# Performance work log

Measured on AMD Instinct MI355X. Metric: run time of the kernel, lower is better.

The kernel has to match this reference:

```python
import math
import jax, jax.numpy as jnp
from jax import lax
import numpy as np

D_MODEL = 2048
BATCH = 4
SEQ = 2048
DEPTH = 4

MEM_LEN = 256
A_HEAD_DIM = 128
A_HEADS = D_MODEL // 256
A_KV_HEADS = A_HEADS // 4
A_GROUP = A_HEADS // A_KV_HEADS
WINDOW = 128
BLOCK = 128
N_BUCKETS = 32
MAX_DISTANCE = 128
B_HEADS = D_MODEL // 512
B_KEY_DIM = 64
B_VAL_DIM = 128
GATE_RANK = 16
GATE_TAU = 16.0
GLA_CHUNK = 16
C_WIDTH = D_MODEL // 4
C_BLOCKS = 4
C_BLOCK_DIM = C_WIDTH // C_BLOCKS
CONV_WIDTH = 4
CONV_LEFT = 2
LRU_C = 8.0
X_HEADS = 4
X_HEAD_DIM = D_MODEL // X_HEADS
D_FF = 4 * D_MODEL
EPS = 1e-6
NEG_INF = -1e30

A_Q = A_HEADS * A_HEAD_DIM
A_KV = A_KV_HEADS * A_HEAD_DIM
B_QK = B_HEADS * B_KEY_DIM
B_V = B_HEADS * B_VAL_DIM
SPLIT_SIZES = (A_Q, A_KV, A_KV, B_QK, B_QK, B_V, B_V, GATE_RANK, GATE_RANK, C_WIDTH, C_WIDTH)
D_IN = sum(SPLIT_SIZES)
D_MIX = A_Q + B_V + C_WIDTH


def rmsnorm(x, g):
    xf = x.astype(jnp.float32)
    y = xf * lax.rsqrt(jnp.mean(jnp.square(xf), axis=-1, keepdims=True) + EPS)
    return (y * g.astype(jnp.float32)).astype(x.dtype)


def t5_bucket(rel):
    nb = N_BUCKETS // 2
    max_exact = nb // 2
    ret = jnp.where(rel > 0, nb, 0)
    n = jnp.abs(rel)
    nf = jnp.maximum(n, 1).astype(jnp.float32)
    large = max_exact + (jnp.log(nf / max_exact) / math.log(MAX_DISTANCE / max_exact)
                         * (nb - max_exact)).astype(jnp.int32)
    large = jnp.minimum(large, nb - 1)
    return ret + jnp.where(n < max_exact, n, large)


def windowed_gqa(q, k, v, rel_table, sink):
    bsz, seq = q.shape[:2]
    nblk = seq // BLOCK
    qb = q.reshape(bsz, nblk, BLOCK, A_KV_HEADS, A_GROUP, A_HEAD_DIM)

    def band(t):
        tp = jnp.pad(t, ((0, 0), (BLOCK, BLOCK), (0, 0), (0, 0)))
        tp = tp.reshape(bsz, nblk + 2, BLOCK, A_KV_HEADS, A_HEAD_DIM)
        return jnp.concatenate([tp[:, :-2], tp[:, 1:-1], tp[:, 2:]], axis=2)

    kb, vb = band(k), band(v)
    s = jnp.einsum('bnqhgd,bnkhd->bnhgqk', qb, kb).astype(jnp.float32) * (A_HEAD_DIM ** -0.5)
    qi = jnp.arange(BLOCK)[:, None]
    kj = jnp.arange(3 * BLOCK)[None, :]
    rel = kj - BLOCK - qi
    bias = rel_table.astype(jnp.float32)[t5_bucket(rel)]
    bias = jnp.transpose(bias, (2, 0, 1)).reshape(A_KV_HEADS, A_GROUP, BLOCK, 3 * BLOCK)
    kpos = jnp.arange(nblk)[:, None] * BLOCK + jnp.arange(3 * BLOCK)[None, :] - BLOCK
    valid = (jnp.abs(rel) <= WINDOW)[None] & ((kpos >= 0) & (kpos < seq))[:, None, :]
    s = jnp.where(valid[None, :, None, None], s + bias, NEG_INF)
    sink_col = jnp.broadcast_to(sink.astype(jnp.float32).reshape(A_KV_HEADS, A_GROUP, 1, 1),
                                s.shape[:-1] + (1,))
    p = jax.nn.softmax(jnp.concatenate([s, sink_col], axis=-1), axis=-1)[..., :-1]
    o = jnp.einsum('bnhgqk,bnkhd->bnqhgd', p.astype(v.dtype), vb)
    return o.reshape(bsz, seq, A_Q)


def gla_chunked(q, k, v, log_a, inclusive):
    bsz, nh, seq, dk = q.shape
    dv = v.shape[-1]
    nc = seq // GLA_CHUNK
    q = q.reshape(bsz, nh, nc, GLA_CHUNK, dk)
    k = k.reshape(bsz, nh, nc, GLA_CHUNK, dk)
    log_a = log_a.reshape(bsz, nh, nc, GLA_CHUNK, dk)
    v = v.reshape(bsz, nh, nc, GLA_CHUNK, dv)
    b = jnp.cumsum(log_a, axis=3)
    idx = jnp.arange(GLA_CHUNK)
    mask = (idx[:, None] >= idx[None, :]) if inclusive else (idx[:, None] > idx[None, :])
    m3 = mask[:, :, None]
    diff = b[:, :, :, :, None, :] - b[:, :, :, None, :, :]
    decay = jnp.where(m3, jnp.exp(jnp.where(m3, diff, 0.0)), 0.0)
    attn = jnp.einsum('bhnid,bhnjd,bhnijd->bhnij', q, k, decay)
    o = jnp.einsum('bhnij,bhnjd->bhnid', attn, v)
    b_last = b[:, :, :, -1, :]
    u = jnp.einsum('bhncd,bhnce->bhnde', k * jnp.exp(b_last[:, :, :, None, :] - b), v)

    def step(state, xs):
        dec, un = xs
        return dec[..., None] * state + un, state

    s0 = jnp.zeros((bsz, nh, dk, dv), jnp.float32)
    _, s_prev = lax.scan(step, s0, (jnp.moveaxis(jnp.exp(b_last), 2, 0), jnp.moveaxis(u, 2, 0)))
    s_prev = jnp.moveaxis(s_prev, 0, 2)
    o = o + jnp.einsum('bhncd,bhnde->bhnce', q * jnp.exp(b), s_prev)
    return o.reshape(bsz, nh, seq, dv)


def gla_mixer(q, k, v, g, zf, zb, w2f, b2f, w2b, b2b, gn):
    bsz, seq = q.shape[:2]
    f32 = jnp.float32

    def heads(t, d):
        return t.astype(f32).reshape(bsz, seq, B_HEADS, d).transpose(0, 2, 1, 3)

    qh = heads(q, B_KEY_DIM) * (B_KEY_DIM ** -0.5)
    kh = heads(k, B_KEY_DIM)
    vh = heads(v, B_VAL_DIM)
    la_f = heads(jax.nn.log_sigmoid(zf.astype(f32) @ w2f.astype(f32) + b2f.astype(f32)) / GATE_TAU, B_KEY_DIM)
    la_b = heads(jax.nn.log_sigmoid(zb.astype(f32) @ w2b.astype(f32) + b2b.astype(f32)) / GATE_TAU, B_KEY_DIM)
    o_f = gla_chunked(qh, kh, vh, la_f, True)
    flip = lambda t: jnp.flip(t, axis=2)
    o_b = flip(gla_chunked(flip(qh), flip(kh), flip(vh), flip(la_b), False))
    o = o_f + o_b
    o = o * lax.rsqrt(jnp.mean(jnp.square(o), axis=-1, keepdims=True) + EPS)
    o = o.transpose(0, 2, 1, 3).reshape(bsz, seq, B_V) * gn.astype(f32)
    return (o * jax.nn.silu(g.astype(f32))).astype(q.dtype)


def linear_scan(a, u, reverse):
    def combine(l, r):
        return (l[0] * r[0], r[0] * l[1] + r[1])
    _, h = lax.associative_scan(combine, (a, u), reverse=reverse, axis=1)
    return h


def rglru_mixer(xc, y, conv_w, conv_b, w_a, b_a, w_x, b_x, lam):
    bsz, seq, _ = xc.shape
    f32 = jnp.float32
    xp = jnp.pad(xc, ((0, 0), (CONV_LEFT, CONV_WIDTH - 1 - CONV_LEFT), (0, 0)))
    xconv = sum(xp[:, j:j + seq] * conv_w[j] for j in range(CONV_WIDTH)) + conv_b
    xf = xconv.astype(f32)
    xblk = xf.reshape(bsz, seq, C_BLOCKS, C_BLOCK_DIM)
    r = jax.nn.sigmoid(jnp.einsum('btgi,sgij->sbtgj', xblk, w_a.astype(f32)).reshape(2, bsz, seq, C_WIDTH)
                       + b_a.astype(f32)[:, None, None])
    i = jax.nn.sigmoid(jnp.einsum('btgi,sgij->sbtgj', xblk, w_x.astype(f32)).reshape(2, bsz, seq, C_WIDTH)
                       + b_x.astype(f32)[:, None, None])
    log_a = -LRU_C * r * jax.nn.softplus(-lam.astype(f32))[:, None, None]
    a = jnp.exp(log_a)
    u = jnp.sqrt(-jnp.expm1(2.0 * log_a)) * (i * xf[None])
    h = linear_scan(a[0], u[0], False) + linear_scan(a[1], u[1], True)
    return (h * jax.nn.gelu(y.astype(f32))).astype(xc.dtype)


def cross_attention(xn, memn, wq, wk, wv, wo):
    bsz, seq, _ = xn.shape
    mlen = memn.shape[1]
    q = (xn @ wq).reshape(bsz, seq, X_HEADS, X_HEAD_DIM)
    k = (memn @ wk).reshape(bsz, mlen, X_HEADS, X_HEAD_DIM)
    v = (memn @ wv).reshape(bsz, mlen, X_HEADS, X_HEAD_DIM)
    s = jnp.einsum('bthd,bmhd->bhtm', q, k).astype(jnp.float32) * (X_HEAD_DIM ** -0.5)
    p = jax.nn.softmax(s, axis=-1)
    o = jnp.einsum('bhtm,bmhd->bthd', p.astype(v.dtype), v).reshape(bsz, seq, D_MODEL)
    return o @ wo


def setup_inputs(seed: int = 0) -> dict:
    key = jax.random.key(seed)
    ks = jax.random.split(key, 32)
    f32 = jnp.float32
    L = DEPTH

    def nrm(k, shape, scale):
        return jax.random.normal(k, shape, f32) * scale

    def gain(k, shape):
        return 1.0 + 0.05 * jax.random.normal(k, shape, f32)

    a_init = jax.random.uniform(ks[17], (L, 2, C_WIDTH), f32, 0.9, 0.999) ** (1.0 / LRU_C)
    lru_lambda = jnp.log(a_init) - jnp.log1p(-a_init)
    return {
        'x': nrm(ks[0], (BATCH, SEQ, D_MODEL), 1.0),
        'mem': nrm(ks[1], (BATCH, MEM_LEN, D_MODEL), 1.0),
        'rel_bias': nrm(ks[2], (N_BUCKETS, A_HEADS), 0.5),
        'w_in': nrm(ks[3], (L, D_MODEL, D_IN), D_MODEL ** -0.5),
        'w_out': nrm(ks[4], (L, D_MIX, D_MODEL), D_MIX ** -0.5),
        'attn_sink': nrm(ks[5], (L, A_HEADS), 0.5),
        'gla_w2_f': nrm(ks[6], (L, GATE_RANK, B_QK), GATE_RANK ** -0.5),
        'gla_b2_f': nrm(ks[7], (L, B_QK), 0.1),
        'gla_w2_b': nrm(ks[8], (L, GATE_RANK, B_QK), GATE_RANK ** -0.5),
        'gla_b2_b': nrm(ks[9], (L, B_QK), 0.1),
        'gla_norm': gain(ks[10], (L, B_V)),
        'conv_w': nrm(ks[11], (L, CONV_WIDTH, C_WIDTH), CONV_WIDTH ** -0.5),
        'conv_b': nrm(ks[12], (L, C_WIDTH), 0.02),
        'lru_wa': nrm(ks[13], (L, 2, C_BLOCKS, C_BLOCK_DIM, C_BLOCK_DIM), C_BLOCK_DIM ** -0.5),
        'lru_ba': nrm(ks[14], (L, 2, C_WIDTH), 0.1),
        'lru_wx': nrm(ks[15], (L, 2, C_BLOCKS, C_BLOCK_DIM, C_BLOCK_DIM), C_BLOCK_DIM ** -0.5),
        'lru_bx': nrm(ks[16], (L, 2, C_WIDTH), 0.1),
        'lru_lambda': lru_lambda,
        'xq': nrm(ks[18], (L, D_MODEL, D_MODEL), D_MODEL ** -0.5),
        'xk': nrm(ks[19], (L, D_MODEL, D_MODEL), D_MODEL ** -0.5),
        'xv': nrm(ks[20], (L, D_MODEL, D_MODEL), D_MODEL ** -0.5),
        'xo': nrm(ks[21], (L, D_MODEL, D_MODEL), D_MODEL ** -0.5),
        'w_up': nrm(ks[22], (L, D_MODEL, D_FF), D_MODEL ** -0.5),
        'w_down': nrm(ks[23], (L, D_FF, D_MODEL), D_FF ** -0.5),
        'norm_mix_pre': gain(ks[24], (L, D_MODEL)),
        'norm_mix_post': gain(ks[25], (L, D_MODEL)),
        'norm_mem': gain(ks[26], (L, D_MODEL)),
        'norm_x_pre': gain(ks[27], (L, D_MODEL)),
        'norm_x_post': gain(ks[28], (L, D_MODEL)),
        'norm_ff_pre': gain(ks[29], (L, D_MODEL)),
        'norm_ff_post': gain(ks[30], (L, D_MODEL)),
    }


def reference(x, mem, rel_bias, w_in, w_out, attn_sink, gla_w2_f, gla_b2_f, gla_w2_b, gla_b2_b,
              gla_norm, conv_w, conv_b, lru_wa, lru_ba, lru_wx, lru_bx, lru_lambda,
              xq, xk, xv, xo, w_up, w_down, norm_mix_pre, norm_mix_post, norm_mem,
              norm_x_pre, norm_x_post, norm_ff_pre, norm_ff_post):
    bsz, seq, _ = x.shape
    offsets = np.cumsum(SPLIT_SIZES)[:-1].tolist()
    for l in range(DEPTH):
        h = rmsnorm(x, norm_mix_pre[l])
        aq, ak, av, bq, bk, bv, bg, zf, zb, cx, cy = jnp.split(h @ w_in[l], offsets, axis=-1)
        oa = windowed_gqa(aq.reshape(bsz, seq, A_HEADS, A_HEAD_DIM),
                          ak.reshape(bsz, seq, A_KV_HEADS, A_HEAD_DIM),
                          av.reshape(bsz, seq, A_KV_HEADS, A_HEAD_DIM),
                          rel_bias, attn_sink[l])
        ob = gla_mixer(bq, bk, bv, bg, zf, zb, gla_w2_f[l], gla_b2_f[l], gla_w2_b[l], gla_b2_b[l], gla_norm[l])
        oc = rglru_mixer(cx, cy, conv_w[l], conv_b[l], lru_wa[l], lru_ba[l], lru_wx[l], lru_bx[l], lru_lambda[l])
        mixed = jnp.concatenate([oa, ob.astype(oa.dtype), oc.astype(oa.dtype)], axis=-1) @ w_out[l]
        x = x + rmsnorm(mixed, norm_mix_post[l])
# ... rest of the reference not shown
```

## Files before the change

### kernel.hip

```cpp
#include <hip/hip_runtime.h>
#include <cstdint>
#include <cstdio>

__device__ __forceinline__ float lane_xor_f(float v, int mask, int lane) { return __builtin_bit_cast(float, __builtin_amdgcn_ds_bpermute((lane ^ mask) << 2, __builtin_bit_cast(int, v))); }
namespace pg8 {
#define PG8_LAS __attribute__((address_space(3)))
typedef unsigned short bf16_t;
typedef short bf16x8 __attribute__((ext_vector_type(8)));
typedef float f32x4 __attribute__((ext_vector_type(4)));
typedef unsigned u32x4 __attribute__((ext_vector_type(4)));
constexpr int BM = 256, BK = 64, HALF = 128, HTB = HALF * BK * 2  , STAGE_BYTES = 8 * HTB, NXCD = 8, WGM = 8;

__host__ __device__ __forceinline__ int lds_byte(int r, int c) { const int st = (r >> 4) * 2 + (c >> 5), rr = r & 15, cc = c & 31, ob = rr * 64 + cc * 2; return st * 1024 + (ob ^ (((ob >> 9) & 1) << 5)); }
__host__ __device__ __forceinline__ void stage_rc(int b, int& R, int& C) { const int st = b / 1024, sb = b % 1024, swz = sb ^ (((sb >> 9) & 1) << 5); R = (st >> 1) * 16 + swz / 64; C = (st & 1) * 32 + (swz % 64) / 2; }
__host__ __device__ __forceinline__ int perm32(int rho) { const int n = rho >> 4, i = rho & 15; return 8 * (i >> 2) + 4 * n + (i & 3); }

struct Unit { int pm, pn, om, on, kind; };
struct Gemm { const bf16_t* A; const bf16_t* Bt; int M, N, K; };

struct StaticOrder {
    int nM, nN, nwg, G, c;
    __host__ __device__ void init(int M, int N, int G_, int c_) { nM = M / BM; nN = N / BM; nwg = nM * nN; G = G_; c = c_; }
    __host__ __device__ bool next(int i, Unit& u) const {
        const long L = (long)i * G + c; if (L >= nwg) return false;
// ... 187 lines not shown
#ifndef PROBE_REP
#define PROBE_REP 0
#endif
#ifndef NWL
#define NWL 4
#endif
constexpr size_t MiB = 1u << 20;
constexpr size_t WS_CTL = 0, CTL_ZERO_BYTES = 1 * MiB;
constexpr size_t WS_W = 1 * MiB, WL_BYTES = 121 * MiB;
constexpr size_t WL_IN = 0, WL_OUT = 16 * MiB, WL_XQ = 24 * MiB, WL_XK = 32 * MiB, WL_XV = 40 * MiB, WL_XO = 48 * MiB, WL_UP = 56 * MiB, WL_DOWN = 88 * MiB, WL_Z = 120 * MiB, WL_LRUG = 120 * MiB + 256 * 1024;
constexpr size_t WS_XN = WS_W + NWL * WL_BYTES;
constexpr size_t WS_MEMN = WS_XN + 32 * MiB;
constexpr size_t WS_KX = WS_MEMN + 16 * MiB;
constexpr size_t WS_VT = WS_KX + 16 * MiB;
constexpr size_t WS_Y = WS_VT + 16 * MiB;
constexpr size_t WS_Z = WS_Y + 64 * MiB;
constexpr size_t WS_BIG = WS_Z + 1 * MiB;
constexpr size_t WS_PB = WS_BIG;
constexpr size_t WS_MIX = WS_BIG + 64 * MiB;
constexpr size_t WS_GLAU = WS_BIG + 96 * MiB;
constexpr size_t WS_MISC = WS_BIG + 128 * MiB;
constexpr size_t WS_H = WS_BIG;
constexpr size_t WS_Q = WS_BIG, WS_O = WS_BIG + 32 * MiB;
constexpr size_t WS_END = WS_BIG + 136 * MiB;
constexpr int CW_TMO = 0, CW_BAR = 4096;

constexpr int RING_OFF = 0, RING_BYTES = 131072, SCR_BYTES = 143360;
constexpr int LDSCTL_OFF = SCR_BYTES, MISC_OFF = LDSCTL_OFF + 320;
constexpr int LDS_BYTES = 147456;

#define GAS __attribute__((address_space(1)))
#define LAS __attribute__((address_space(3)))
typedef unsigned short bf16;
typedef unsigned v4u __attribute__((ext_vector_type(4)));
typedef unsigned v2u __attribute__((ext_vector_type(2)));
typedef float f32x4 __attribute__((ext_vector_type(4)));
typedef short bf16x8 __attribute__((ext_vector_type(8)));
typedef short s16x4 __attribute__((ext_vector_type(4)));
#define LDS_WAIT() asm volatile("s_waitcnt lgkmcnt(0)" ::: "memory")
#define VM_WAIT() asm volatile("s_waitcnt vmcnt(0)" ::: "memory")
__device__ __forceinline__ unsigned f2bf(float f) { unsigned u = __builtin_bit_cast(unsigned, f); return (u + 0x7fffu + ((u >> 16) & 1u)) >> 16; }
__device__ __forceinline__ unsigned pk2(float lo, float hi) { return f2bf(lo) | (f2bf(hi) << 16); }
__device__ __forceinline__ float bf2f(unsigned short b) { return __builtin_bit_cast(float, (unsigned)b << 16); }
__device__ __forceinline__ float wave_sum(float v, int lane) {
#pragma unroll
    for (int o = 1; o < 64; o <<= 1) v += lane_xor_f(v, o, lane);
    return v;
// ... 102 lines not shown
        for (int j = 0; j < 4; ++j) { const unsigned yy[4] = {yv[i][j].x, yv[i][j].y, yv[i][j].z, yv[i][j].w};
#pragma unroll
            for (int e = 0; e < 4; ++e) { const float a = bf2f((unsigned short)(yy[e] & 0xffffu)), b = bf2f((unsigned short)(yy[e] >> 16)); s += a * a + b * b; } }
        const float r = rsqrtf(wave_sum(s, lane) * (1.f / D) + EPS);
        float s2 = 0.f;
        GAS v4u* xr = (GAS v4u*)(xb0 + i * stride_el);
#pragma unroll
        for (int j = 0; j < 4; ++j) { const int ch = lane + 64 * j;
            const float gg[8] = {ga[j].x, ga[j].y, ga[j].z, ga[j].w, gb[j].x, gb[j].y, gb[j].z, gb[j].w};
            const unsigned yy[4] = {yv[i][j].x, yv[i][j].y, yv[i][j].z, yv[i][j].w}, xx[4] = {xv[i][j].x, xv[i][j].y, xv[i][j].z, xv[i][j].w};
            float xn[8];
#pragma unroll
            for (int e = 0; e < 4; ++e) {
                xn[2 * e] = bf2f((unsigned short)(xx[e] & 0xffffu)) + bf2f((unsigned short)(yy[e] & 0xffffu)) * r * gg[2 * e];
                xn[2 * e + 1] = bf2f((unsigned short)(xx[e] >> 16)) + bf2f((unsigned short)(yy[e] >> 16)) * r * gg[2 * e + 1];
                s2 += xn[2 * e] * xn[2 * e] + xn[2 * e + 1] * xn[2 * e + 1]; }
            v4u w; w.x = pk2(xn[0], xn[1]); w.y = pk2(xn[2], xn[3]); w.z = pk2(xn[4], xn[5]); w.w = pk2(xn[6], xn[7]); xr[ch] = w;
            if (outf0) { GAS f32x4* of = (GAS f32x4*)(outf0 + i * stride_el); of[2 * ch] = (f32x4){xn[0], xn[1], xn[2], xn[3]}; of[2 * ch + 1] = (f32x4){xn[4], xn[5], xn[6], xn[7]}; } }
        s2 = wave_sum(s2, lane);
        if (lane == 0) rs0[i * rs_stride] = rsqrtf(s2 * (1.f / D) + EPS);
    }
}
__device__ __forceinline__ void zgemm(const Frame& F, const bf16* XN, const bf16* WZ, const float* RS, float* Z) {
    const int lane = F.lane, g = lane >> 4, c = lane & 15;
    for (int tile = F.wave * F.G + F.bx; tile < (M / 16) * 2; tile += NWAVES * F.G) {
        const int rt = tile >> 1, ct = tile & 1;
        const bf16* ap = XN + (size_t)(rt * 16 + c) * D + g * 8;
        const bf16* bp = WZ + (size_t)(ct * 16 + c) * D + g * 8;
        f32x4 acc = {0.f, 0.f, 0.f, 0.f};
#pragma unroll 8
        for (int ks = 0; ks < D / 32; ++ks) { const bf16x8 a = *(const GAS bf16x8*)(ap + ks * 32); const bf16x8 b = *(const GAS bf16x8*)(bp + ks * 32); acc = __builtin_amdgcn_mfma_f32_16x16x32_bf16(a, b, acc, 0, 0, 0); }
#pragma unroll
        for (int r = 0; r < 4; ++r) Z[(size_t)(rt * 16 + 4 * g + r) * 32 + ct * 16 + c] = acc[r] * RS[rt * 16 + 4 * g + r];
    }
}

#define XB_TMO      128
#define XB_XCNT(j)  (256  + 64 * (j))
#define XB_XSUB(j)  (1280 + 64 * (j))
#define XB_XGEN(j)  (2304 + 64 * (j))
#define XB_TOP      3328
#define XB_TOPGEN   3392
#define XCD_BAR_WORDS 3456
#define XB_SPIN_CAP (1u << 18)
#define LAS __attribute__((address_space(3)))

__device__ __forceinline__ unsigned xb_ld(unsigned* p)              { return __hip_atomic_load(p, __ATOMIC_RELAXED, __HIP_MEMORY_SCOPE_AGENT); }
__device__ __forceinline__ unsigned xb_add(unsigned* p, unsigned v) { return __hip_atomic_fetch_add(p, v, __ATOMIC_RELAXED, __HIP_MEMORY_SCOPE_AGENT); }
__device__ __forceinline__ unsigned xb_xcc_id() { return (unsigned)__builtin_amdgcn_s_getreg((3 << 11) | 20) & 0xFu; }
#define XB_SPIN(cond, bar) do { unsigned _sp = 0; while (cond) { __builtin_amdgcn_s_sleep(1); \
    if ((++_sp & 255u) == 0u) { if (xb_ld(&(bar)[XB_TMO])) break; if (_sp > XB_SPIN_CAP) { atomicAdd(&(bar)[XB_TMO], 1u); break; } } } } while (0)

struct XcdBarrier {
    unsigned* bar; unsigned x;
    volatile LAS unsigned* st;
};
// ... 106 lines not shown
        __syncthreads();
        float cf[8], cb[8], totf, totb;
        gla_gates(F, zreg, W, cf, cb, totf, totb);
#pragma unroll
        for (int i = 0; i < 8; ++i) { const int t = tg * 8 + i; const float kk = bf2f(kraw[i]);
            *(LAS unsigned short*)(F.lds + GL_A + t * 144 + k * 2) = (unsigned short)f2bf(kk * __expf(totf - cf[i]));
            *(LAS unsigned short*)(F.lds + GL_B + t * 144 + k * 2) = (unsigned short)f2bf(kk * __expf(totb - cb[i])); }
        const size_t ub = (size_t)(b * 4 + h) * 32 + n;
        if (tg == 0) { DEC[ub * 64 + k] = __expf(totf); DEC[(ub + 512) * 64 + k] = __expf(totb); }
        gla_store_v(F, vr);
        __syncthreads();
        bf16x8 vf[2];
#pragma unroll
        for (int ts = 0; ts < 2; ++ts) vf[ts] = tr_frag(VI + (32 * ts + 8 * g + (c >> 2)) * GL_VS + (16 * w + 4 * (c & 3)) * 2, 4 * GL_VS);
#pragma unroll
        for (int d = 0; d < 2; ++d) {
            LAS unsigned char* KS = F.lds + (d ? GL_B : GL_A);
            float* Ud = U + (ub + (size_t)d * 512) * 8192;
#pragma unroll
            for (int kt = 0; kt < 4; ++kt) {
                f32x4 acc = {0.f, 0.f, 0.f, 0.f};
#pragma unroll
                for (int ts = 0; ts < 2; ++ts) { const bf16x8 af = tr_frag(KS + (32 * ts + 8 * g + (c >> 2)) * 144 + (16 * kt + 4 * (c & 3)) * 2, 4 * 144);
                    acc = __builtin_amdgcn_mfma_f32_16x16x32_bf16(af, vf[ts], acc, 0, 0, 0); }
#pragma unroll
                for (int r = 0; r < 4; ++r) Ud[(16 * kt + 4 * g + r) * 128 + 16 * w + c] = acc[r];
            }
        }
    }
}
__device__ __forceinline__ void gla_state_phase(const Frame& F, float* __restrict__ U, const float* __restrict__ DEC) {
    typedef float f32x2 __attribute__((ext_vector_type(2)));
    for (int id = F.bx * NTHREADS + F.tid; id < 32 * 64 * 64; id += F.G * NTHREADS) {
        const int seq = id >> 12, k = (id >> 6) & 63, e2 = id & 63, d = seq >> 4, bh = seq & 15;
        GAS f32x2* p0 = (GAS f32x2*)(U + ((size_t)d * 512 + bh * 32) * 8192 + k * 128) + e2;
        const float* d0 = DEC + ((size_t)d * 512 + bh * 32) * 64 + k;
        f32x2 u[32]; float dc[32];
#pragma unroll
        for (int n = 0; n < 32; ++n) { u[n] = p0[(size_t)n * 4096]; dc[n] = d0[n * 64]; }
        f32x2 S = {0.f, 0.f};
        if (d == 0) {
#pragma unroll
            for (int n = 0; n < 32; ++n) { const f32x2 t = u[n]; u[n] = S; S = S * dc[n] + t; }
        } else {
#pragma unroll
            for (int n = 31; n >= 0; --n) { const f32x2 t = u[n]; u[n] = S; S = S * dc[n] + t; }
        }
#pragma unroll
        for (int n = 0; n < 32; ++n) p0[(size_t)n * 4096] = u[n];
// ... 69 lines not shown
#pragma unroll
        for (int tt = 0; tt < 4; ++tt)
#pragma unroll
            for (int r = 0; r < 4; ++r) OF[(16 * tt + 4 * g + r) * 132 + 16 * w + c] = acc[tt][r];
        __syncthreads();
        {   const int t = tid >> 3, c16 = (tid & 7) * 16;
            float o[16]; float ss = 0.f;
#pragma unroll
            for (int e = 0; e < 16; ++e) { o[e] = OF[t * 132 + c16 + e]; ss += o[e] * o[e]; }
            ss += lane_xor_f(ss, 1, lane); ss += lane_xor_f(ss, 2, lane); ss += lane_xor_f(ss, 4, lane);
            const float rs = rsqrtf(ss * (1.f / 128.f) + EPS);
            const unsigned gg[8] = {g0.x, g0.y, g0.z, g0.w, g1.x, g1.y, g1.z, g1.w};
            unsigned oo[8];
#pragma unroll
            for (int e = 0; e < 8; ++e) { const float ga = bf2f((unsigned short)(gg[e] & 0xffffu)), gb = bf2f((unsigned short)(gg[e] >> 16));
                oo[e] = pk2(o[2 * e] * rs * gn[h * 128 + c16 + 2 * e] * (ga * sigmoidf_(ga)), o[2 * e + 1] * rs * gn[h * 128 + c16 + 2 * e + 1] * (gb * sigmoidf_(gb))); }
            v4u o0, o1; o0.x = oo[0]; o0.y = oo[1]; o0.z = oo[2]; o0.w = oo[3]; o1.x = oo[4]; o1.y = oo[5]; o1.z = oo[6]; o1.w = oo[7];
            *(GAS v4u*)(MIX + (m0 + t) * D + 1024 + h * 128 + c16) = o0; *(GAS v4u*)(MIX + (m0 + t) * D + 1024 + h * 128 + c16 + 8) = o1;
        }
    }
}
constexpr int LRU_LD = 132;
constexpr size_t MISC_CAR_A = 0, MISC_CAR_H = 1 * MiB, MISC_CIN = 2 * MiB, MISC_RS = 4 * MiB;
template <bool FINAL>
__device__ __forceinline__ void lru_phase(const Frame& F, const bf16* __restrict__ PB, const bf16* __restrict__ LRUG, const float* __restrict__ cw, const float* __restrict__ cb,
                                          const float* __restrict__ ba, const float* __restrict__ bx, const float* __restrict__ lam, float* __restrict__ CAR_A, float* __restrict__ CAR_H,
                                          const float* __restrict__ CIN, bf16* __restrict__ MIX) {
    LAS float* XF = (LAS float*)(F.lds);
    LAS float* AS = (LAS float*)(F.lds + 33792);
    LAS float* US = (LAS float*)(F.lds + 2 * 33792);
    LAS unsigned char* XB = F.lds + 3 * 33792;
    const int tid = F.tid, lane = F.lane, g4 = lane >> 4, c = lane & 15, w = F.wave;
    const bool g_const = (F.G & 3) == 0;
    int g_loaded = -1;
    bf16x8 waf[2][4], wxf[2][4]; float bav[2], bxv[2], spv[2], w0[4], w1[4], cb0 = 0.f, cb1 = 0.f;
    for (int unit = F.bx; unit < BATCH * 32 * 4; unit += F.G) {
        const int b = unit >> 7, n = (unit >> 2) & 31, g = unit & 3, t0 = n * 64;
        if (!g_const || g != g_loaded) {
            const int j = 16 * w + c, chj = g * 128 + j;
#pragma unroll
            for (int s = 0; s < 2; ++s) {
                const bf16* wap = LRUG + ((size_t)((s * 2 + 0) * 4 + g) * 128 + j) * 128 + g4 * 8;
                const bf16* wxp = LRUG + ((size_t)((s * 2 + 1) * 4 + g) * 128 + j) * 128 + g4 * 8;
#pragma unroll
                for (int ks = 0; ks < 4; ++ks) { waf[s][ks] = *(const GAS bf16x8*)(wap + ks * 32); wxf[s][ks] = *(const GAS bf16x8*)(wxp + ks * 32); }
                bav[s] = ba[s * 512 + chj]; bxv[s] = bx[s * 512 + chj]; spv[s] = softplusf_(-lam[s * 512 + chj]);
            }
            const int ch = g * 128 + 2 * (tid & 63);
#pragma unroll
            for (int jj = 0; jj < 4; ++jj) { w0[jj] = cw[jj * 512 + ch]; w1[jj] = cw[jj * 512 + ch + 1]; }
            cb0 = cb[ch]; cb1 = cb[ch + 1];
            g_loaded = g;
        }
        __syncthreads();
        {
            const int ch2 = tid & 63, tb = (tid >> 6) * 8, ch = g * 128 + 2 * ch2;
            const float b0 = cb0, b1 = cb1;
            float x0[11], x1[11];
#pragma unroll
            for (int i = 0; i < 11; ++i) { const int t = t0 + tb - 2 + i; unsigned v = 0u; if (t >= 0 && t < SEQ) v = *(const GAS unsigned*)(PB + (size_t)(b * SEQ + t) * NPB + PB_CX + ch);
                x0[i] = bf2f((unsigned short)(v & 0xffffu)); x1[i] = bf2f((unsigned short)(v >> 16)); }
#pragma unroll
            for (int r = 0; r < 8; ++r) { float y0 = b0, y1 = b1;
#pragma unroll
                for (int j = 0; j < 4; ++j) { y0 += x0[r + j] * w0[j]; y1 += x1[r + j] * w1[j]; }
                XF[(tb + r) * LRU_LD + 2 * ch2] = y0; XF[(tb + r) * LRU_LD + 2 * ch2 + 1] = y1;
                *(LAS unsigned*)(XB + (tb + r) * 272 + ch2 * 4) = pk2(y0, y1); }
        }
        __syncthreads();
#pragma unroll
        for (int s = 0; s < 2; ++s) {
            {
                const int j = 16 * w + c;
                LAS float* U = s == 0 ? US : XF;
#pragma unroll
                for (int tt = 0; tt < 4; ++tt) {
                    f32x4 ga = {0.f, 0.f, 0.f, 0.f}, gx = {0.f, 0.f, 0.f, 0.f};
#pragma unroll
                    for (int ks = 0; ks < 4; ++ks) { const bf16x8 xf = *(const LAS bf16x8*)(XB + (16 * tt + c) * 272 + ks * 64 + g4 * 16);
                        ga = __builtin_amdgcn_mfma_f32_16x16x32_bf16(xf, waf[s][ks], ga, 0, 0, 0); gx = __builtin_amdgcn_mfma_f32_16x16x32_bf16(xf, wxf[s][ks], gx, 0, 0, 0); }
#pragma unroll
                    for (int r = 0; r < 4; ++r) { const int t = 16 * tt + 4 * g4 + r;
                        const float rg = sigmoidf_(ga[r] + bav[s]), ig = sigmoidf_(gx[r] + bxv[s]);
                        const float a = __builtin_amdgcn_exp2f(-8.f * 1.4426950408889634f * rg * spv[s]);
                        const float xv = XF[t * LRU_LD + j];
                        AS[t * LRU_LD + j] = a; U[t * LRU_LD + j] = __builtin_amdgcn_sqrtf(fmaxf(1.f - a * a, 0.f)) * (ig * xv); }
                }
            }
            __syncthreads();
            if (tid < 128) {
                LAS float* U = s == 0 ? US : XF;
                const size_t ci = ((size_t)((s * BATCH + b) * 32 + n)) * 512 + g * 128 + tid;
                float h = FINAL ? CIN[ci] : 0.f, ap = 1.f;
#pragma unroll 8
                for (int st = 0; st < 64; ++st) { const int t = s ? 63 - st : st; const float a = AS[t * LRU_LD + tid], u = U[t * LRU_LD + tid]; h = a * h + u; ap *= a;
                    if (FINAL) { if (s == 0) US[t * LRU_LD + tid] = h; else US[t * LRU_LD + tid] += h; } }
                if (!FINAL) { CAR_A[ci] = ap; CAR_H[ci] = h; }
            }
            __syncthreads();
        }
        if (FINAL) {
            const int t = tid >> 3, c16 = (tid & 7) * 16;
            const size_t m = (size_t)b * SEQ + t0 + t;
            const v4u y0 = *(const GAS v4u*)(PB + m * NPB + PB_CY + g * 128 + c16), y1 = *(const GAS v4u*)(PB + m * NPB + PB_CY + g * 128 + c16 + 8);
            const unsigned yy[8] = {y0.x, y0.y, y0.z, y0.w, y1.x, y1.y, y1.z, y1.w};
            unsigned oo[8];
#pragma unroll
            for (int e = 0; e < 8; ++e) { const float ya = bf2f((unsigned short)(yy[e] & 0xffffu)), yb = bf2f((unsigned short)(yy[e] >> 16));
                oo[e] = pk2(US[t * LRU_LD + c16 + 2 * e] * gelu_tanh(ya), US[t * LRU_LD + c16 + 2 * e + 1] * gelu_tanh(yb)); }
            v4u o0, o1; o0.x = oo[0]; o0.y = oo[1]; o0.z = oo[2]; o0.w = oo[3]; o1.x = oo[4]; o1.y = oo[5]; o1.z = oo[6]; o1.w = oo[7];
            *(GAS v4u*)(MIX + m * D + 1536 + g * 128 + c16) = o0; *(GAS v4u*)(MIX + m * D + 1536 + g * 128 + c16 + 8) = o1;
        }
    }
}
__device__ __forceinline__ void lru_carry_phase(const Frame& F, const float* __restrict__ CAR_A, const float* __restrict__ CAR_H, float* __restrict__ CIN) {
    const int id = F.bx * NTHREADS + F.tid;
    if (id < 2 * BATCH * 512) {
        const int s = id >> 11, b = (id >> 9) & 3, ch = id & 511;
        float h = 0.f;
        for (int st = 0; st < 32; ++st) { const int n = s ? 31 - st : st; const size_t ci = ((size_t)((s * BATCH + b) * 32 + n)) * 512 + ch;
            CIN[ci] = h; h = CAR_A[ci] * h + CAR_H[ci]; }
    }
}
#define WA_LOAD(colbase, u_) do { const int b_ = (u_) >> 7, hkv_ = (((u_) >> 4) & 7) >> 2, q0_ = ((u_) & 15) * 128; \
    _Pragma("unroll") for (int i_ = 0; i_ < 12; ++i_) { const int ch_ = tid + NTHREADS * i_, r_ = ch_ >> 4, col_ = ch_ & 15; int j_ = q0_ - 128 + r_; j_ = j_ < 0 ? 0 : (j_ > SEQ - 1 ? SEQ - 1 : j_); \
        kreg[i_] = *(const GAS v4u*)(PB + (size_t)(b_ * SEQ + j_) * NPB + (colbase) + hkv_ * 128 + col_ * 8); } } while (0)
#define WA_STORE(stride_) do { _Pragma("unroll") for (int i_ = 0; i_ < 12; ++i_) { const int ch_ = tid + NTHREADS * i_, r_ = ch_ >> 4, col_ = ch_ & 15; \
        *(LAS v4u*)(KS + r_ * (stride_) + col_ * 16) = kreg[i_]; } } while (0)
__device__ __forceinline__ void wattn_phase(const Frame& F, const bf16* __restrict__ PB, const float* __restrict__ rel_bias, const float* __restrict__ sink, bf16* __restrict__ MIX) {
    LAS unsigned char* KS = F.lds;
    LAS float* btab = (LAS float*)(F.lds + 384 * 288);
    const int lane = F.lane, g = lane >> 4, c = lane & 15, w = F.wave, tid = F.tid;
    constexpr int NUNITS = BATCH * 8 * (SEQ / 128);
    v4u kreg[12];
    int unit = F.bx, bias_hq = -1;
    if (unit < NUNITS) WA_LOAD(O_AK, unit);
    while (unit < NUNITS) {
        const int b = unit >> 7, hq = (unit >> 4) & 7, qb = unit & 15;
        const int q0 = qb * 128;
        __syncthreads();
        WA_STORE(272);
        if (hq != bias_hq) { if (tid < 304) { const int rel = tid - 143; btab[tid] = (rel >= -128 && rel <= 128) ? rel_bias[t5_bucket(rel) * 8 + hq] : -1e30f; } bias_hq = hq; }
        __syncthreads();
        WA_LOAD(O_AV, unit);
        f32x4 S[17];
#pragma unroll
        for (int kt = 0; kt < 17; ++kt) S[kt] = (f32x4){0.f, 0.f, 0.f, 0.f};
        const bf16* qrow = PB + (size_t)(b * SEQ + q0 + 16 * w + c) * NPB + O_AQ + hq * 128 + g * 8;
#pragma unroll
        for (int ks = 0; ks < 4; ++ks) {
            const bf16x8 qf = *(const GAS bf16x8*)(qrow + ks * 32);
#pragma unroll
            for (int kt = 0; kt < 17; ++kt) { const bf16x8 kf = *(const LAS bf16x8*)(KS + (16 * w + 16 * kt + c) * 272 + ks * 64 + g * 16); S[kt] = __builtin_amdgcn_mfma_f32_16x16x32_bf16(kf, qf, S[kt], 0, 0, 0);
                if (kt == 8 || kt == 16) __builtin_amdgcn_sched_barrier(0); }
        }
        const float snk = sink[hq];
        float mx = snk;
        const int row_lo = (qb == 0) ? 128 : 0, row_n = ((qb == SEQ / 128 - 1) ? 256 : 384) - row_lo;
#pragma unroll
        for (int kt = 0; kt < 17; ++kt)
#pragma unroll
            for (int r = 0; r < 4; ++r) {
                const int row = 16 * w + 16 * kt + 4 * g + r;
                const float bias = btab[(4 * g - c + 15) + 16 * kt + r];
                const float s = ((unsigned)(row - row_lo) < (unsigned)row_n) ? S[kt][r] * 0.08838834764831845f + bias : -1e30f;
                S[kt][r] = s; mx = fmaxf(mx, s);
                if (r == 3 && (kt & 1)) __builtin_amdgcn_sched_barrier(0);
            }
        mx = fmaxf(mx, lane_xor_f(mx, 16, lane)); mx = fmaxf(mx, lane_xor_f(mx, 32, lane));
        float sum = 0.f;
#pragma unroll
        for (int kt = 0; kt < 17; ++kt)
#pragma unroll
            for (int r = 0; r < 4; ++r) { const float p = __builtin_amdgcn_exp2f((S[kt][r] - mx) * 1.4426950408889634f); S[kt][r] = p; sum += p; }
        sum += lane_xor_f(sum, 16, lane); sum += lane_xor_f(sum, 32, lane);
        sum += __builtin_amdgcn_exp2f((snk - mx) * 1.4426950408889634f);
        const float inv = 1.f / sum;
        bf16x8 pf[9];
#pragma unroll
// ... 166 lines not shown
            }
            if (l == 0) for (int m = gw; m < M; m += NGW) init_row(F.lane, ka_->in[0] + (size_t)m * D, XN + (size_t)m * D, RS + m);
            for (int lc = lc0; lc < lc1; ++lc)
                for (int m = gw; m < MM; m += NGW) norm_row(F.lane, ka_->in[1] + (size_t)m * D, ka_->in[26] + (size_t)lc * D, (bf16*)(ws + WS_MEMN) + ((size_t)lc * MM + m) * D, nullptr);
        }
        if (l_it == 0 || NWL == 1) SEAM(pb + PH_CONV);
        for (int rep_ = 0; rep_ < REPS(1); ++rep_) if (IN(pb + PH_KV)) { PHASE_BEGIN();
            const int lc0 = (NWL == 1) ? l : (l == 0 ? 0 : DEPTH), lc1 = (NWL == 1) ? l + 1 : DEPTH;
            if (lc1 > lc0) {
                const bf16* base = (const bf16*)(ws + WS_W);
                pg8::Gemm g{base, base, 0, 0, D};
                pg8::KvOrder S; S.G = F.G; S.c = F.bx; S.NL = lc1 - lc0; S.l0 = lc0;
                S.memn_p0 = (int)((WS_MEMN - WS_W) / MiB) + 4 * lc0; S.memn_ps = 4;
                S.xk_p0 = (int)(((size_t)(lc0 % NWL) * WL_BYTES + WL_XK) / MiB); S.xv_p0 = (int)(((size_t)(lc0 % NWL) * WL_BYTES + WL_XV) / MiB); S.w_ps = (int)(WL_BYTES / MiB);
                pg8::EpiBf16<0> E{(bf16*)(ws + WS_KX), D, (bf16*)(ws + WS_VT), MM, nullptr};
                pg8::gemm_phase<pg8::EpiBf16<0>, pg8::KvOrder, true, true>(F.lds + RING_OFF, g, S, E, F.tid);
            }
        }
        if (l_it == 0 || NWL == 1) SEAM(pb + PH_KV);
        for (int rep_ = 0; rep_ < REPS(2); ++rep_) if (IN(pb + PH_IN)) { if (rep_ > 0 && (PROBE_REP & 1024)) xcd_barrier(bar); PHASE_BEGIN();
            pg8::Gemm g{XN, (const bf16*)(wl + WL_IN), M, NPB, D}; pg8::StaticOrder S; S.init(M, NPB, F.G, F.bx);
            pg8::EpiBf16<0> E{(bf16*)(ws + WS_PB), NPB, nullptr, 0, RS};
            pg8::gemm_phase<pg8::EpiBf16<0>, pg8::StaticOrder, true, true>(F.lds + RING_OFF, g, S, E, F.tid);
            zgemm(F, XN, (const bf16*)(wl + WL_Z), RS, (float*)(ws + WS_Z));
        }
        SEAM(pb + PH_IN);
        if (IN(pb + PH_X1)) { PHASE_BEGIN();
            for (int rep_ = 0; rep_ < REPS(3); ++rep_) gla_u_phase(F, (const bf16*)(ws + WS_PB), (const float*)(ws + WS_Z), ka_->in[6] + (size_t)l * 4096, ka_->in[7] + (size_t)l * 256, ka_->in[8] + (size_t)l * 4096, ka_->in[9] + (size_t)l * 256,
                        (float*)(ws + WS_GLAU), (float*)(ws + WS_MISC + MISC_DEC));
            for (int rep_ = 0; rep_ < REPS(5); ++rep_) lru_phase<false>(F, (const bf16*)(ws + WS_PB), (const bf16*)(wl + WL_LRUG), ka_->in[11] + (size_t)l * 2048, ka_->in[12] + (size_t)l * 512, ka_->in[14] + (size_t)l * 1024, ka_->in[16] + (size_t)l * 1024, ka_->in[17] + (size_t)l * 1024,
                             (float*)(ws + WS_MISC + MISC_CAR_A), (float*)(ws + WS_MISC + MISC_CAR_H), nullptr, nullptr); }
        SEAM(pb + PH_X1);
        if (IN(pb + PH_X2)) { PHASE_BEGIN();
            gla_state_phase(F, (float*)(ws + WS_GLAU), (const float*)(ws + WS_MISC + MISC_DEC));
            lru_carry_phase(F, (const float*)(ws + WS_MISC + MISC_CAR_A), (const float*)(ws + WS_MISC + MISC_CAR_H), (float*)(ws + WS_MISC + MISC_CIN));
            for (int rep_ = 0; rep_ < REPS(6); ++rep_) wattn_phase(F, (const bf16*)(ws + WS_PB), ka_->in[2], ka_->in[5] + l * 8, (bf16*)(ws + WS_MIX)); }
        SEAM(pb + PH_X2);
        if (IN(pb + PH_X3)) { PHASE_BEGIN();
            for (int rep_ = 0; rep_ < REPS(7); ++rep_) gla_o_phase(F, (const bf16*)(ws + WS_PB), (const float*)(ws + WS_Z), ka_->in[6] + (size_t)l * 4096, ka_->in[7] + (size_t)l * 256, ka_->in[8] + (size_t)l * 4096, ka_->in[9] + (size_t)l * 256,
                        (const float*)(ws + WS_GLAU), ka_->in[10] + (size_t)l * 512, (bf16*)(ws + WS_MIX));
            for (int rep_ = 0; rep_ < REPS(8); ++rep_) lru_phase<true>(F, (const bf16*)(ws + WS_PB), (const bf16*)(wl + WL_LRUG), ka_->in[11] + (size_t)l * 2048, ka_->in[12] + (size_t)l * 512, ka_->in[14] + (size_t)l * 1024, ka_->in[16] + (size_t)l * 1024, ka_->in[17] + (size_t)l * 1024,
                            nullptr, nullptr, (const float*)(ws + WS_MISC + MISC_CIN), (bf16*)(ws + WS_MIX)); }
        SEAM(pb + PH_X3);
        for (int rep_ = 0; rep_ < REPS(2); ++rep_) if (IN(pb + PH_OUT)) { if (rep_ > 0 && (PROBE_REP & 1024)) xcd_barrier(bar); PHASE_BEGIN();
            pg8::Gemm g{(const bf16*)(ws + WS_MIX), (const bf16*)(wl + WL_OUT), M, D, D}; pg8::StaticOrder S; S.init(M, D, F.G, F.bx);
            pg8::EpiBf16<0> E{Y, D, nullptr, 0, nullptr};
            pg8::gemm_phase<pg8::EpiBf16<0>, pg8::StaticOrder, true, true>(F.lds + RING_OFF, g, S, E, F.tid);
        }
        SEAM(pb + PH_OUT);
        if (IN(pb + PH_RN1)) { PHASE_BEGIN(); if (NGW * 4 == M) resid_rows<4>(F.lane, XN + (size_t)gw * D, Y + (size_t)gw * D, (size_t)NGW * D, ka_->in[25] + (size_t)l * D, RS + gw, (size_t)NGW, nullptr); else for (int m = gw; m < M; m += NGW) resid_row(F.lane, XN + (size_t)m * D, Y + (size_t)m * D, ka_->in[25] + (size_t)l * D, RS + m, nullptr);  if (PROBE_REP & 2048) resid_rows<4>(F.lane, XN + (size_t)gw * D, Y + (size_t)gw * D, (size_t)NGW * D, (const float*)(ws + WS_CTL + 512 * 1024), RS + gw, (size_t)NGW, nullptr); }
        SEAM(pb + PH_RN1);
        for (int rep_ = 0; rep_ < REPS(2); ++rep_) if (IN(pb + PH_Q)) { if (rep_ > 0 && (PROBE_REP & 1024)) xcd_barrier(bar); PHASE_BEGIN();
            pg8::Gemm g{XN, (const bf16*)(wl + WL_XQ), M, D, D}; pg8::StaticOrder S; S.init(M, D, F.G, F.bx);
            pg8::EpiBf16<0> E{(bf16*)(ws + WS_Q), D, nullptr, 0, RS};
            pg8::gemm_phase<pg8::EpiBf16<0>, pg8::StaticOrder, true, true>(F.lds + RING_OFF, g, S, E, F.tid);
        }
        SEAM(pb + PH_Q);
        for (int rep_ = 0; rep_ < REPS(4); ++rep_) if (IN(pb + PH_XA)) { PHASE_BEGIN(); xattn_phase(F, (const bf16*)(ws + WS_Q), (const bf16*)(ws + WS_KX) + (size_t)l * MM * D, (const bf16*)(ws + WS_VT) + (size_t)l * D * MM, (bf16*)(ws + WS_O)); }
        SEAM(pb + PH_XA);
        for (int rep_ = 0; rep_ < REPS(2); ++rep_) if (IN(pb + PH_O)) { if (rep_ > 0 && (PROBE_REP & 1024)) xcd_barrier(bar); PHASE_BEGIN();
            pg8::Gemm g{(const bf16*)(ws + WS_O), (const bf16*)(wl + WL_XO), M, D, D}; pg8::StaticOrder S; S.init(M, D, F.G, F.bx);
            pg8::EpiBf16<0> E{Y, D, nullptr, 0, nullptr};
            pg8::gemm_phase<pg8::EpiBf16<0>, pg8::StaticOrder, true, true>(F.lds + RING_OFF, g, S, E, F.tid);
        }
        SEAM(pb + PH_O);
// ... 47 lines not shown
```

Measured before the change: 4.448 ms.

## Replace second RG-LRU recurrence pass with prefix-product correction and split-K zgemm

After: 4.313 ms. 3.0% less time.

```diff
diff --git a/kernel.hip b/kernel.hip
--- a/kernel.hip
+++ b/kernel.hip
@@ -233,7 +233,8 @@
 constexpr size_t WS_MISC = WS_BIG + 128 * MiB;
 constexpr size_t WS_H = WS_BIG;
 constexpr size_t WS_Q = WS_BIG, WS_O = WS_BIG + 32 * MiB;
-constexpr size_t WS_END = WS_BIG + 136 * MiB;
+constexpr size_t WS_LRU = WS_BIG + 136 * MiB;
+constexpr size_t WS_END = WS_LRU + 24 * MiB;
 constexpr int CW_TMO = 0, CW_BAR = 4096;
 
 constexpr int RING_OFF = 0, RING_BYTES = 131072, SCR_BYTES = 143360;
@@ -382,16 +383,27 @@
     }
 }
 __device__ __forceinline__ void zgemm(const Frame& F, const bf16* XN, const bf16* WZ, const float* RS, float* Z) {
-    const int lane = F.lane, g = lane >> 4, c = lane & 15;
-    for (int tile = F.wave * F.G + F.bx; tile < (M / 16) * 2; tile += NWAVES * F.G) {
-        const int rt = tile >> 1, ct = tile & 1;
-        const bf16* ap = XN + (size_t)(rt * 16 + c) * D + g * 8;
-        const bf16* bp = WZ + (size_t)(ct * 16 + c) * D + g * 8;
-        f32x4 acc = {0.f, 0.f, 0.f, 0.f};
+    const int lane = F.lane, g = lane >> 4, c = lane & 15, w = F.wave, kq = w & 3;
+    LAS f32x4* red = (LAS f32x4*)F.lds;
+    for (int rb = F.bx; rb < M / 32; rb += F.G) {
+        const int rt = rb * 2 + (w >> 2);
+        const bf16* ap = XN + (size_t)(rt * 16 + c) * D + kq * 512 + g * 8;
+        const bf16* b0 = WZ + (size_t)c * D + kq * 512 + g * 8; const bf16* b1p = WZ + (size_t)(16 + c) * D + kq * 512 + g * 8;
+        f32x4 acc0 = {0.f, 0.f, 0.f, 0.f}, acc1 = {0.f, 0.f, 0.f, 0.f};
 #pragma unroll 8
-        for (int ks = 0; ks < D / 32; ++ks) { const bf16x8 a = *(const GAS bf16x8*)(ap + ks * 32); const bf16x8 b = *(const GAS bf16x8*)(bp + ks * 32); acc = __builtin_amdgcn_mfma_f32_16x16x32_bf16(a, b, acc, 0, 0, 0); }
-#pragma unroll
-        for (int r = 0; r < 4; ++r) Z[(size_t)(rt * 16 + 4 * g + r) * 32 + ct * 16 + c] = acc[r] * RS[rt * 16 + 4 * g + r];
+        for (int ks = 0; ks < 16; ++ks) { const bf16x8 a = *(const GAS bf16x8*)(ap + ks * 32), x = *(const GAS bf16x8*)(b0 + ks * 32), y = *(const GAS bf16x8*)(b1p + ks * 32);
+            acc0 = __builtin_amdgcn_mfma_f32_16x16x32_bf16(a, x, acc0, 0, 0, 0); acc1 = __builtin_amdgcn_mfma_f32_16x16x32_bf16(a, y, acc1, 0, 0, 0); }
+        __syncthreads();
+        red[(w * 2 + 0) * 64 + lane] = acc0; red[(w * 2 + 1) * 64 + lane] = acc1;
+        __syncthreads();
+        if (kq == 0) {
+#pragma unroll
+            for (int ct = 0; ct < 2; ++ct) { f32x4 s = red[(w * 2 + ct) * 64 + lane];
+#pragma unroll
+                for (int q = 1; q < 4; ++q) s += red[((w + q) * 2 + ct) * 64 + lane];
+#pragma unroll
+                for (int r = 0; r < 4; ++r) { const int m = rt * 16 + 4 * g + r; Z[(size_t)m * 32 + ct * 16 + c] = s[r] * RS[m]; } }
+        }
     }
 }
 
@@ -544,9 +556,8 @@
                 f32x4 acc = {0.f, 0.f, 0.f, 0.f};
 #pragma unroll
                 for (int ts = 0; ts < 2; ++ts) { const bf16x8 af = tr_frag(KS + (32 * ts + 8 * g + (c >> 2)) * 144 + (16 * kt + 4 * (c & 3)) * 2, 4 * 144);
-                    acc = __builtin_amdgcn_mfma_f32_16x16x32_bf16(af, vf[ts], acc, 0, 0, 0); }
-#pragma unroll
-                for (int r = 0; r < 4; ++r) Ud[(16 * kt + 4 * g + r) * 128 + 16 * w + c] = acc[r];
+                    acc = __builtin_amdgcn_mfma_f32_16x16x32_bf16(vf[ts], af, acc, 0, 0, 0); }
+                *(GAS f32x4*)(Ud + (16 * kt + c) * 128 + 16 * w + 4 * g) = acc;
             }
         }
     }
@@ -662,14 +673,14 @@
 }
 constexpr int LRU_LD = 132;
 constexpr size_t MISC_CAR_A = 0, MISC_CAR_H = 1 * MiB, MISC_CIN = 2 * MiB, MISC_RS = 4 * MiB;
-template <bool FINAL>
 __device__ __forceinline__ void lru_phase(const Frame& F, const bf16* __restrict__ PB, const bf16* __restrict__ LRUG, const float* __restrict__ cw, const float* __restrict__ cb,
                                           const float* __restrict__ ba, const float* __restrict__ bx, const float* __restrict__ lam, float* __restrict__ CAR_A, float* __restrict__ CAR_H,
-                                          const float* __restrict__ CIN, bf16* __restrict__ MIX) {
+                                          bf16* __restrict__ LS, bf16* __restrict__ LPF, bf16* __restrict__ LPB) {
     LAS float* XF = (LAS float*)(F.lds);
     LAS float* AS = (LAS float*)(F.lds + 33792);
     LAS float* US = (LAS float*)(F.lds + 2 * 33792);
     LAS unsigned char* XB = F.lds + 3 * 33792;
+    LAS unsigned short* PT = (LAS unsigned short*)(F.lds + 3 * 33792 + 17408);
     const int tid = F.tid, lane = F.lane, g4 = lane >> 4, c = lane & 15, w = F.wave;
     const bool g_const = (F.G & 3) == 0;
     int g_loaded = -1;
@@ -710,6 +721,10 @@
         __syncthreads();
 #pragma unroll
         for (int s = 0; s < 2; ++s) {
+            if (s == 1) {
+                const int t = tid >> 3, c16 = (tid & 7) * 16; const size_t m = (size_t)b * SEQ + t0 + t;
+                const v4u p0 = *(const LAS v4u*)(PT + t * 128 + c16), p1 = *(const LAS v4u*)(PT + t * 128 + c16 + 8);
+                *(GAS v4u*)(LPF + m * 512 + g * 128 + c16) = p0; *(GAS v4u*)(LPF + m * 512 + g * 128 + c16 + 8) = p1; }
             {
                 const int j = 16 * w + c;
                 LAS float* U = s == 0 ? US : XF;
@@ -731,35 +746,65 @@
             if (tid < 128) {
                 LAS float* U = s == 0 ? US : XF;
                 const size_t ci = ((size_t)((s * BATCH + b) * 32 + n)) * 512 + g * 128 + tid;
-                float h = FINAL ? CIN[ci] : 0.f, ap = 1.f;
+                float h = 0.f, ap = 1.f;
 #pragma unroll 8
                 for (int st = 0; st < 64; ++st) { const int t = s ? 63 - st : st; const float a = AS[t * LRU_LD + tid], u = U[t * LRU_LD + tid]; h = a * h + u; ap *= a;
-                    if (FINAL) { if (s == 0) US[t * LRU_LD + tid] = h; else US[t * LRU_LD + tid] += h; } }
-                if (!FINAL) { CAR_A[ci] = ap; CAR_H[ci] = h; }
+                    PT[t * 128 + tid] = (unsigned short)f2bf(ap);
+                    if (s == 0) US[t * LRU_LD + tid] = h; else US[t * LRU_LD + tid] += h; }
+                CAR_A[ci] = ap; CAR_H[ci] = h;
             }
             __syncthreads();
         }
-        if (FINAL) {
+        {
             const int t = tid >> 3, c16 = (tid & 7) * 16;
             const size_t m = (size_t)b * SEQ + t0 + t;
-            const v4u y0 = *(const GAS v4u*)(PB + m * NPB + PB_CY + g * 128 + c16), y1 = *(const GAS v4u*)(PB + m * NPB + PB_CY + g * 128 + c16 + 8);
-            const unsigned yy[8] = {y0.x, y0.y, y0.z, y0.w, y1.x, y1.y, y1.z, y1.w};
             unsigned oo[8];
 #pragma unroll
-            for (int e = 0; e < 8; ++e) { const float ya = bf2f((unsigned short)(yy[e] & 0xffffu)), yb = bf2f((unsigned short)(yy[e] >> 16));
-                oo[e] = pk2(US[t * LRU_LD + c16 + 2 * e] * gelu_tanh(ya), US[t * LRU_LD + c16 + 2 * e + 1] * gelu_tanh(yb)); }
+            for (int e = 0; e < 8; ++e) oo[e] = pk2(US[t * LRU_LD + c16 + 2 * e], US[t * LRU_LD + c16 + 2 * e + 1]);
             v4u o0, o1; o0.x = oo[0]; o0.y = oo[1]; o0.z = oo[2]; o0.w = oo[3]; o1.x = oo[4]; o1.y = oo[5]; o1.z = oo[6]; o1.w = oo[7];
-            *(GAS v4u*)(MIX + m * D + 1536 + g * 128 + c16) = o0; *(GAS v4u*)(MIX + m * D + 1536 + g * 128 + c16 + 8) = o1;
-        }
+            *(GAS v4u*)(LS + m * 512 + g * 128 + c16) = o0; *(GAS v4u*)(LS + m * 512 + g * 128 + c16 + 8) = o1;
+            const v4u p0 = *(const LAS v4u*)(PT + t * 128 + c16), p1 = *(const LAS v4u*)(PT + t * 128 + c16 + 8);
+            *(GAS v4u*)(LPB + m * 512 + g * 128 + c16) = p0; *(GAS v4u*)(LPB + m * 512 + g * 128 + c16 + 8) = p1;
+        }
+    }
+}
+__device__ __forceinline__ void lru_out_phase(const Frame& F, const bf16* __restrict__ PB, const bf16* __restrict__ LS, const bf16* __restrict__ LPF, const bf16* __restrict__ LPB, const float* __restrict__ CIN, bf16* __restrict__ MIX) {
+    for (int task = F.bx * NTHREADS + F.tid; task < M * 64; task += F.G * NTHREADS) {
+        const int m = task >> 6, c8 = (task & 63) * 8, b = m / SEQ, n = (m % SEQ) >> 6;
+        const v4u sv = *(const GAS v4u*)(LS + (size_t)m * 512 + c8), pf = *(const GAS v4u*)(LPF + (size_t)m * 512 + c8), pb = *(const GAS v4u*)(LPB + (size_t)m * 512 + c8);
+        const v4u yv = *(const GAS v4u*)(PB + (size_t)m * NPB + PB_CY + c8);
+        const GAS f32x4* cfp = (const GAS f32x4*)(CIN + ((size_t)((0 * BATCH + b) * 32 + n)) * 512 + c8); const GAS f32x4* cbp = (const GAS f32x4*)(CIN + ((size_t)((1 * BATCH + b) * 32 + n)) * 512 + c8);
+        const f32x4 cf0 = cfp[0], cf1 = cfp[1], cb0 = cbp[0], cb1 = cbp[1];
+        const float cf[8] = {cf0.x, cf0.y, cf0.z, cf0.w, cf1.x, cf1.y, cf1.z, cf1.w}, cbv[8] = {cb0.x, cb0.y, cb0.z, cb0.w, cb1.x, cb1.y, cb1.z, cb1.w};
+        const unsigned ss[4] = {sv.x, sv.y, sv.z, sv.w}, pp[4] = {pf.x, pf.y, pf.z, pf.w}, qq[4] = {pb.x, pb.y, pb.z, pb.w}, yy[4] = {yv.x, yv.y, yv.z, yv.w};
+        unsigned oo[4];
+#pragma unroll
+        for (int e = 0; e < 4; ++e) {
+            const float h0 = bf2f((unsigned short)(ss[e] & 0xffffu)) + bf2f((unsigned short)(pp[e] & 0xffffu)) * cf[2 * e] + bf2f((unsigned short)(qq[e] & 0xffffu)) * cbv[2 * e];
+            const float h1 = bf2f((unsigned short)(ss[e] >> 16)) + bf2f((unsigned short)(pp[e] >> 16)) * cf[2 * e + 1] + bf2f((unsigned short)(qq[e] >> 16)) * cbv[2 * e + 1];
+            oo[e] = pk2(h0 * gelu_tanh(bf2f((unsigned short)(yy[e] & 0xffffu))), h1 * gelu_tanh(bf2f((unsigned short)(yy[e] >> 16)))); }
+        v4u o; o.x = oo[0]; o.y = oo[1]; o.z = oo[2]; o.w = oo[3];
+        *(GAS v4u*)(MIX + (size_t)m * D + 1536 + c8) = o;
     }
 }
 __device__ __forceinline__ void lru_carry_phase(const Frame& F, const float* __restrict__ CAR_A, const float* __restrict__ CAR_H, float* __restrict__ CIN) {
     const int id = F.bx * NTHREADS + F.tid;
     if (id < 2 * BATCH * 512) {
         const int s = id >> 11, b = (id >> 9) & 3, ch = id & 511;
+        const size_t base = ((size_t)((s * BATCH + b) * 32)) * 512 + ch;
+        float av[32], hv[32];
+#pragma unroll
+        for (int n = 0; n < 32; ++n) { av[n] = CAR_A[base + (size_t)n * 512]; hv[n] = CAR_H[base + (size_t)n * 512]; }
         float h = 0.f;
-        for (int st = 0; st < 32; ++st) { const int n = s ? 31 - st : st; const size_t ci = ((size_t)((s * BATCH + b) * 32 + n)) * 512 + ch;
-            CIN[ci] = h; h = CAR_A[ci] * h + CAR_H[ci]; }
+        if (s == 0) {
+#pragma unroll
+            for (int n = 0; n < 32; ++n) { const float t = hv[n]; hv[n] = h; h = av[n] * h + t; }
+        } else {
+#pragma unroll
+            for (int n = 31; n >= 0; --n) { const float t = hv[n]; hv[n] = h; h = av[n] * h + t; }
+        }
+#pragma unroll
+        for (int n = 0; n < 32; ++n) CIN[base + (size_t)n * 512] = hv[n];
     }
 }
 #define WA_LOAD(colbase, u_) do { const int b_ = (u_) >> 7, hkv_ = (((u_) >> 4) & 7) >> 2, q0_ = ((u_) & 15) * 128; \
@@ -773,28 +818,30 @@
     const int lane = F.lane, g = lane >> 4, c = lane & 15, w = F.wave, tid = F.tid;
     constexpr int NUNITS = BATCH * 8 * (SEQ / 128);
     v4u kreg[12];
-    int unit = F.bx, bias_hq = -1;
+    int unit = F.bx, bias_hq = -1; float snk = 0.f;
     if (unit < NUNITS) WA_LOAD(O_AK, unit);
     while (unit < NUNITS) {
         const int b = unit >> 7, hq = (unit >> 4) & 7, qb = unit & 15;
         const int q0 = qb * 128;
         __syncthreads();
         WA_STORE(272);
-        if (hq != bias_hq) { if (tid < 304) { const int rel = tid - 143; btab[tid] = (rel >= -128 && rel <= 128) ? rel_bias[t5_bucket(rel) * 8 + hq] : -1e30f; } bias_hq = hq; }
+        if (hq != bias_hq) { if (tid < 304) { const int rel = tid - 143; btab[tid] = (rel >= -128 && rel <= 128) ? rel_bias[t5_bucket(rel) * 8 + hq] : -1e30f; } snk = sink[hq]; bias_hq = hq; }
         __syncthreads();
+        const bf16* qrow = PB + (size_t)(b * SEQ + q0 + 16 * w + c) * NPB + O_AQ + hq * 128 + g * 8;
+        bf16x8 qfr[4];
+#pragma unroll
+        for (int ks = 0; ks < 4; ++ks) qfr[ks] = *(const GAS bf16x8*)(qrow + ks * 32);
         WA_LOAD(O_AV, unit);
         f32x4 S[17];
 #pragma unroll
         for (int kt = 0; kt < 17; ++kt) S[kt] = (f32x4){0.f, 0.f, 0.f, 0.f};
-        const bf16* qrow = PB + (size_t)(b * SEQ + q0 + 16 * w + c) * NPB + O_AQ + hq * 128 + g * 8;
 #pragma unroll
         for (int ks = 0; ks < 4; ++ks) {
-            const bf16x8 qf = *(const GAS bf16x8*)(qrow + ks * 32);
+            const bf16x8 qf = qfr[ks];
 #pragma unroll
             for (int kt = 0; kt < 17; ++kt) { const bf16x8 kf = *(const LAS bf16x8*)(KS + (16 * w + 16 * kt + c) * 272 + ks * 64 + g * 16); S[kt] = __builtin_amdgcn_mfma_f32_16x16x32_bf16(kf, qf, S[kt], 0, 0, 0);
                 if (kt == 8 || kt == 16) __builtin_amdgcn_sched_barrier(0); }
         }
-        const float snk = sink[hq];
         float mx = snk;
         const int row_lo = (qb == 0) ? 128 : 0, row_n = ((qb == SEQ / 128 - 1) ? 256 : 384) - row_lo;
 #pragma unroll
@@ -1007,14 +1054,14 @@
             pg8::Gemm g{XN, (const bf16*)(wl + WL_IN), M, NPB, D}; pg8::StaticOrder S; S.init(M, NPB, F.G, F.bx);
             pg8::EpiBf16<0> E{(bf16*)(ws + WS_PB), NPB, nullptr, 0, RS};
             pg8::gemm_phase<pg8::EpiBf16<0>, pg8::StaticOrder, true, true>(F.lds + RING_OFF, g, S, E, F.tid);
-            zgemm(F, XN, (const bf16*)(wl + WL_Z), RS, (float*)(ws + WS_Z));
+            for (int rz_ = 0; rz_ < 1 + ((PROBE_REP >> 12) & 1); ++rz_) zgemm(F, XN, (const bf16*)(wl + WL_Z), RS, (float*)(ws + WS_Z));
         }
         SEAM(pb + PH_IN);
         if (IN(pb + PH_X1)) { PHASE_BEGIN();
             for (int rep_ = 0; rep_ < REPS(3); ++rep_) gla_u_phase(F, (const bf16*)(ws + WS_PB), (const float*)(ws + WS_Z), ka_->in[6] + (size_t)l * 4096, ka_->in[7] + (size_t)l * 256, ka_->in[8] + (size_t)l * 4096, ka_->in[9] + (size_t)l * 256,
                         (float*)(ws + WS_GLAU), (float*)(ws + WS_MISC + MISC_DEC));
-            for (int rep_ = 0; rep_ < REPS(5); ++rep_) lru_phase<false>(F, (const bf16*)(ws + WS_PB), (const bf16*)(wl + WL_LRUG), ka_->in[11] + (size_t)l * 2048, ka_->in[12] + (size_t)l * 512, ka_->in[14] + (size_t)l * 1024, ka_->in[16] + (size_t)l * 1024, ka_->in[17] + (size_t)l * 1024,
-                             (float*)(ws + WS_MISC + MISC_CAR_A), (float*)(ws + WS_MISC + MISC_CAR_H), nullptr, nullptr); }
+            for (int rep_ = 0; rep_ < REPS(5); ++rep_) lru_phase(F, (const bf16*)(ws + WS_PB), (const bf16*)(wl + WL_LRUG), ka_->in[11] + (size_t)l * 2048, ka_->in[12] + (size_t)l * 512, ka_->in[14] + (size_t)l * 1024, ka_->in[16] + (size_t)l * 1024, ka_->in[17] + (size_t)l * 1024,
+                             (float*)(ws + WS_MISC + MISC_CAR_A), (float*)(ws + WS_MISC + MISC_CAR_H), (bf16*)(ws + WS_LRU), (bf16*)(ws + WS_LRU) + (size_t)M * 512, (bf16*)(ws + WS_LRU) + (size_t)2 * M * 512); }
         SEAM(pb + PH_X1);
         if (IN(pb + PH_X2)) { PHASE_BEGIN();
             gla_state_phase(F, (float*)(ws + WS_GLAU), (const float*)(ws + WS_MISC + MISC_DEC));
@@ -1024,8 +1071,7 @@
         if (IN(pb + PH_X3)) { PHASE_BEGIN();
             for (int rep_ = 0; rep_ < REPS(7); ++rep_) gla_o_phase(F, (const bf16*)(ws + WS_PB), (const float*)(ws + WS_Z), ka_->in[6] + (size_t)l * 4096, ka_->in[7] + (size_t)l * 256, ka_->in[8] + (size_t)l * 4096, ka_->in[9] + (size_t)l * 256,
                         (const float*)(ws + WS_GLAU), ka_->in[10] + (size_t)l * 512, (bf16*)(ws + WS_MIX));
-            for (int rep_ = 0; rep_ < REPS(8); ++rep_) lru_phase<true>(F, (const bf16*)(ws + WS_PB), (const bf16*)(wl + WL_LRUG), ka_->in[11] + (size_t)l * 2048, ka_->in[12] + (size_t)l * 512, ka_->in[14] + (size_t)l * 1024, ka_->in[16] + (size_t)l * 1024, ka_->in[17] + (size_t)l * 1024,
-                            nullptr, nullptr, (const float*)(ws + WS_MISC + MISC_CIN), (bf16*)(ws + WS_MIX)); }
+            for (int rep_ = 0; rep_ < REPS(8); ++rep_) lru_out_phase(F, (const bf16*)(ws + WS_PB), (const bf16*)(ws + WS_LRU), (const bf16*)(ws + WS_LRU) + (size_t)M * 512, (const bf16*)(ws + WS_LRU) + (size_t)2 * M * 512, (const float*)(ws + WS_MISC + MISC_CIN), (bf16*)(ws + WS_MIX)); }
         SEAM(pb + PH_X3);
         for (int rep_ = 0; rep_ < REPS(2); ++rep_) if (IN(pb + PH_OUT)) { if (rep_ > 0 && (PROBE_REP & 1024)) xcd_barrier(bar); PHASE_BEGIN();
             pg8::Gemm g{(const bf16*)(ws + WS_MIX), (const bf16*)(wl + WL_OUT), M, D, D}; pg8::StaticOrder S; S.init(M, D, F.G, F.bx);
```
